# Performance work log

Measured on AMD Instinct MI355X. Metric: run time of the kernel, lower is better.

Reference implementation:

```python
import math, functools
import jax, jax.numpy as jnp
from jax import lax

D_MODEL = 2048
BATCH = 8
SEQ = 4096
DEPTH = 4

GRID_W = 64
CTX_LEN = 256
CHUNK = 128
VW = 2048
H_R = 8
R_DK = 128
R_DV = VW // H_R
H_M = 8
M_DK = 128
M_DV = VW // H_M
R_QK = H_R * R_DK
M_QK = H_M * M_DK
N_GATES = 4 * H_M
IN_SIZES = (R_QK, R_QK, VW, VW, M_QK, M_QK, VW, VW, N_GATES, 2 * D_MODEL)
IN_COLS = 2 * R_QK + 2 * VW + 2 * M_QK + 2 * VW + N_GATES + 2 * D_MODEL
D_FF = 5632
CONV_W = 3
N_MOD = 6
ROPE_BASE = 10000.0
EPS = 1e-6


def rms_norm(x, g):
    xf = x.astype(jnp.float32)
    y = xf * lax.rsqrt(jnp.mean(xf * xf, axis=-1, keepdims=True) + EPS)
    return (y * g.astype(jnp.float32)).astype(x.dtype)


def head_rms(y, g):
    H, d = y.shape[1], y.shape[3]
    y = y * lax.rsqrt(jnp.mean(y * y, axis=-1, keepdims=True) + EPS)
    return y * g.astype(jnp.float32).reshape(H, 1, d)


def modulate(h, shift, scale):
    return h * (1 + scale) + shift


def dwconv(x, w, b):
    T = x.shape[1]
    half = w.shape[0] // 2
    xp = jnp.pad(x, ((0, 0), (half, half), (0, 0)))
    out = b
    for k in range(w.shape[0]):
        out = out + xp[:, k:k + T] * w[k]
    return out


def split_cols(p, sizes):
    offs, o = [], 0
    for s in sizes[:-1]:
        o += s
        offs.append(o)
    return jnp.split(p, offs, axis=-1)


def split_heads(x, h):
    B, T, _ = x.shape
    return x.reshape(B, T, h, -1).transpose(0, 2, 1, 3)


def merge_heads(x):
    B, H, T, d = x.shape
    return x.transpose(0, 2, 1, 3).reshape(B, T, H * d)


def rope_1d(x, pos):
    half = x.shape[-1] // 2
    freqs = ROPE_BASE ** (-jnp.arange(half, dtype=jnp.float32) / half)
    ang = pos[:, None] * freqs[None, :]
    cos, sin = jnp.cos(ang).astype(x.dtype), jnp.sin(ang).astype(x.dtype)
    x1, x2 = x[..., :half], x[..., half:]
    return jnp.concatenate([x1 * cos - x2 * sin, x1 * sin + x2 * cos], axis=-1)


def axial_rope(x, rows, cols):
    half = x.shape[-1] // 2
    return jnp.concatenate([rope_1d(x[..., :half], rows), rope_1d(x[..., half:], cols)], axis=-1)


def to_chunks(a):
    B, H, T = a.shape[:3]
    a = a.reshape((B, H, T // CHUNK, CHUNK) + a.shape[3:])
    return jnp.moveaxis(a, 2, 0)


def from_chunks(a):
    a = jnp.moveaxis(a, 0, 2)
    B, H, N, L = a.shape[:4]
    return a.reshape((B, H, N * L) + a.shape[4:])


def retention_scan(q, k, v, state0, log_gamma):
    q, k, v = (a.astype(jnp.float32) for a in (q, k, v))
    idx = jnp.arange(CHUNK, dtype=jnp.float32)
    lg = log_gamma.astype(jnp.float32)[:, None, None]
    rel = idx[:, None] - idx[None, :]
    intra = jnp.where(rel >= 0, jnp.exp(jnp.maximum(rel, 0.0) * lg), 0.0)
    q_dec = jnp.exp((idx + 1.0)[:, None] * lg)
    k_dec = jnp.exp((CHUNK - 1.0 - idx)[:, None] * lg)
    chunk_dec = jnp.exp(CHUNK * lg)

    def step(S, inp):
        qc, kc, vc = inp
        s = jnp.einsum('bhid,bhjd->bhij', qc, kc) * intra
        y = jnp.einsum('bhij,bhjv->bhiv', s, vc) + jnp.einsum('bhid,bhdv->bhiv', qc * q_dec, S)
        S = chunk_dec * S + jnp.einsum('bhjd,bhjv->bhdv', kc * k_dec, vc)
        return S, y

    S, ys = lax.scan(step, state0, (to_chunks(q), to_chunks(k), to_chunks(v)))
    return from_chunks(ys), S


def mlstm_scan(q, k, v, ig, lf, state0):
    q, k, v = (a.astype(jnp.float32) for a in (q, k, v))
    causal = jnp.tril(jnp.ones((CHUNK, CHUNK), dtype=bool))

    def step(carry, inp):
        C, n, m = carry
        qc, kc, vc, ic, fc = inp
        b = jnp.cumsum(fc, axis=-1)
        d = jnp.where(causal, b[..., :, None] - b[..., None, :] + ic[..., None, :], -jnp.inf)
        inter = b + m[..., None]
        m_t = jnp.maximum(d.max(axis=-1), inter)
        s = jnp.einsum('bhid,bhjd->bhij', qc, kc) * jnp.exp(d - m_t[..., None])
        a = jnp.exp(inter - m_t)
        num = jnp.einsum('bhij,bhjv->bhiv', s, vc) + a[..., None] * jnp.einsum('bhid,bhdv->bhiv', qc, C)
        den = s.sum(axis=-1) + a * jnp.einsum('bhid,bhd->bhi', qc, n)
        h = num / jnp.maximum(jnp.abs(den), jnp.exp(-m_t))[..., None]
        b_end = b[..., -1]
        loc = b_end[..., None] - b + ic
        m_new = jnp.maximum(b_end + m, loc.max(axis=-1))
        w = jnp.exp(loc - m_new[..., None])
        decay = jnp.exp(b_end + m - m_new)
        C = decay[..., None, None] * C + jnp.einsum('bhj,bhjd,bhjv->bhdv', w, kc, vc)
        n = decay[..., None] * n + jnp.einsum('bhj,bhjd->bhd', w, kc)
        return (C, n, m_new), h

    state, hs = lax.scan(step, state0, tuple(to_chunks(a) for a in (q, k, v, ig, lf)))
    return from_chunks(hs), state


def run_bidirectional(scan_f, scan_b, init, ctx_f, lat_f, ctx_b, lat_b):
    rev = lambda xs: tuple(jnp.flip(a, axis=2) for a in xs)
    yc_f, st_f = scan_f(*ctx_f, init)
    yl_f, _ = scan_f(*lat_f, st_f)
    yc_b, st_b = scan_b(*rev(ctx_b), init)
    yl_b, _ = scan_b(*rev(lat_b), st_b)
    return yc_f + jnp.flip(yc_b, axis=2), yl_f + jnp.flip(yl_b, axis=2)


def project_stream(h, w_in, conv_w, conv_b, gate_b, rope_pos):
    B, T, _ = h.shape
    rq, rk, rv, rg, mq, mk, mv, mo, mg, merge = split_cols(h @ w_in, IN_SIZES)
    mqk = jax.nn.silu(dwconv(jnp.concatenate([mq, mk], axis=-1), conv_w, conv_b))
    mq, mk = mqk[..., :M_QK], mqk[..., M_QK:]
    rq = split_heads(rq, H_R) * (R_DK ** -0.5)
    rk = split_heads(rk, H_R)
    if rope_pos is not None:
        rq = axial_rope(rq, *rope_pos)
        rk = axial_rope(rk, *rope_pos)
    ret = (rq, rk, split_heads(rv, H_R))
    gates = (mg.astype(jnp.float32) + gate_b.astype(jnp.float32).reshape(-1))
    gates = gates.reshape(B, T, 4, H_M).transpose(2, 0, 3, 1)
    mq_h = split_heads(mq, H_M) * (M_DK ** -0.5)
    mk_h = split_heads(mk, H_M)
    mv_h = split_heads(mv, H_M)
    ml_f = (mq_h, mk_h, mv_h, gates[0], jax.nn.log_sigmoid(gates[1]))
    ml_b = (mq_h, mk_h, mv_h, gates[2], jax.nn.log_sigmoid(gates[3]))
    return ret, ml_f, ml_b, (rg, mo, merge)


def branch_merge(yr, ym, gates, head_norm_w, w_ret_out, w_mlstm_out, w_o, dtype):
    rg, mo, merge = gates
    yr = merge_heads(head_rms(yr, head_norm_w[0])).astype(dtype) * jax.nn.silu(rg)
    ym = merge_heads(head_rms(ym, head_norm_w[1])).astype(dtype) * jax.nn.sigmoid(mo)
    gr, gm = jnp.split(merge, 2, axis=-1)
    y = jax.nn.sigmoid(gr) * (yr @ w_ret_out) + jax.nn.sigmoid(gm) * (ym @ w_mlstm_out)
    return y @ w_o


def token_mixer(hc, hl, w_in, conv_w, conv_b, gate_b, decay_exp, head_norm_w,
                w_ret_out, w_mlstm_out, w_o, rope_pos, with_ctx_out):
    ret_c, mf_c, mb_c, g_c = project_stream(hc, w_in, conv_w, conv_b, gate_b, None)
    ret_l, mf_l, mb_l, g_l = project_stream(hl, w_in, conv_w, conv_b, gate_b, rope_pos)
    B = hl.shape[0]
    log_gamma = jnp.log1p(-jnp.exp2(-decay_exp.astype(jnp.float32)))
    r_init = jnp.zeros((B, H_R, R_DK, R_DV), jnp.float32)
    yr_c, yr_l = run_bidirectional(functools.partial(retention_scan, log_gamma=log_gamma[0]),
                                   functools.partial(retention_scan, log_gamma=log_gamma[1]),
                                   r_init, ret_c, ret_l, ret_c, ret_l)
    m_init = (jnp.zeros((B, H_M, M_DK, M_DV), jnp.float32),
              jnp.zeros((B, H_M, M_DK), jnp.float32),
              jnp.zeros((B, H_M), jnp.float32))
    ym_c, ym_l = run_bidirectional(mlstm_scan, mlstm_scan, m_init, mf_c, mf_l, mb_c, mb_l)
    out_l = branch_merge(yr_l, ym_l, g_l, head_norm_w, w_ret_out, w_mlstm_out, w_o, hl.dtype)
    out_c = None
    if with_ctx_out:
        out_c = branch_merge(yr_c, ym_c, g_c, head_norm_w, w_ret_out, w_mlstm_out, w_o, hc.dtype)
    return out_c, out_l


def conv_ffn(h, w_up, conv_w, conv_b, w_down):
    u = dwconv(h @ w_up, conv_w, conv_b)
    a, g = jnp.split(u, 2, axis=-1)
    return (jax.nn.silu(a) * g) @ w_down


def setup_inputs(seed: int = 0) -> dict:
    key = jax.random.key(seed)
    ks = jax.random.split(key, 20)
    f32 = jnp.float32
    nrm = lambda k, shape, s: jax.random.normal(k, shape, f32) * s
    gate_base = jnp.stack([jnp.zeros((H_M,), f32), jnp.linspace(3.0, 6.0, H_M, dtype=f32),
                           jnp.zeros((H_M,), f32), jnp.linspace(3.0, 6.0, H_M, dtype=f32)])
    decay_base = 5.0 + jnp.arange(H_R, dtype=f32)
    return {
        'x': nrm(ks[0], (BATCH, SEQ, D_MODEL), 1.0),
        'c': nrm(ks[1], (BATCH, D_MODEL), 1.0),
        'ctx': nrm(ks[2], (BATCH, CTX_LEN, D_MODEL), 1.0),
        'c_ctx': nrm(ks[3], (D_MODEL,), 1.0),
        'w_ada': nrm(ks[4], (DEPTH, D_MODEL, N_MOD * D_MODEL), 0.5 * D_MODEL ** -0.5),
        'b_ada': nrm(ks[5], (DEPTH, N_MOD * D_MODEL), 0.02),
        'norm_w': 1.0 + nrm(ks[6], (DEPTH, 4, D_MODEL), 0.02),
        'w_in': nrm(ks[7], (DEPTH, D_MODEL, IN_COLS), D_MODEL ** -0.5),
        'mlstm_conv_w': nrm(ks[8], (DEPTH, CONV_W, 2 * M_QK), CONV_W ** -0.5),
        'mlstm_conv_b': nrm(ks[9], (DEPTH, 2 * M_QK), 0.02),
        'mlstm_gate_b': gate_base[None] + nrm(ks[10], (DEPTH, 4, H_M), 0.1),
        'ret_decay_exp': decay_base[None, None] + nrm(ks[11], (DEPTH, 2, H_R), 0.1),
        'head_norm_w': 1.0 + nrm(ks[12], (DEPTH, 2, VW), 0.02),
        'w_ret_out': nrm(ks[13], (DEPTH, VW, D_MODEL), VW ** -0.5),
        'w_mlstm_out': nrm(ks[14], (DEPTH, VW, D_MODEL), VW ** -0.5),
        'w_o': nrm(ks[15], (DEPTH, D_MODEL, D_MODEL), D_MODEL ** -0.5),
        'w_up': nrm(ks[16], (DEPTH, D_MODEL, 2 * D_FF), D_MODEL ** -0.5),
        'ffn_conv_w': nrm(ks[17], (DEPTH, CONV_W, 2 * D_FF), CONV_W ** -0.5),
        'ffn_conv_b': nrm(ks[18], (DEPTH, 2 * D_FF), 0.02),
        'w_down': nrm(ks[19], (DEPTH, D_FF, D_MODEL), D_FF ** -0.5),
    }


def reference(x, c, ctx, c_ctx, w_ada, b_ada, norm_w, w_in, mlstm_conv_w, mlstm_conv_b,
              mlstm_gate_b, ret_decay_exp, head_norm_w, w_ret_out, w_mlstm_out, w_o,
              w_up, ffn_conv_w, ffn_conv_b, w_down):
    T = x.shape[1]
    ROWS = T // GRID_W
    rows = jnp.repeat(jnp.arange(ROWS, dtype=jnp.float32), GRID_W)
    cols = jnp.tile(jnp.arange(GRID_W, dtype=jnp.float32), ROWS)
    s_c = jax.nn.silu(c)
    s_cc = jax.nn.silu(c_ctx)
    xl, xc = x, ctx
    for l in range(DEPTH):
        last = l == DEPTH - 1
        sh1, sc1, g1, sh2, sc2, g2 = jnp.split((s_c @ w_ada[l] + b_ada[l])[:, None, :], N_MOD, axis=-1)
        csh1, csc1, cg1, csh2, csc2, cg2 = jnp.split(s_cc @ w_ada[l] + b_ada[l], N_MOD, axis=-1)
        hl = modulate(rms_norm(xl, norm_w[l, 0]), sh1, sc1)
        hc = modulate(rms_norm(xc, norm_w[l, 0]), csh1, csc1)
        out_c, out_l = token_mixer(hc, hl, w_in[l], mlstm_conv_w[l], mlstm_conv_b[l], mlstm_gate_b[l],
                                   ret_decay_exp[l], head_norm_w[l], w_ret_out[l], w_mlstm_out[l], w_o[l],
                                   (rows, cols), not last)
        xl = xl + g1 * rms_norm(out_l, norm_w[l, 1])
        hl = modulate(rms_norm(xl, norm_w[l, 2]), sh2, sc2)
# ... rest of the reference not shown
```

## Files before the change

### kernel.hip

```cpp
#include <hip/hip_runtime.h>
#include <cstdio>
#include <cstdint>

namespace pg8 {
#define PG8_LAS __attribute__((address_space(3)))
typedef unsigned short bf16_t;
typedef short bf16x8 __attribute__((ext_vector_type(8)));
typedef float f32x4 __attribute__((ext_vector_type(4)));
typedef unsigned u32x4 __attribute__((ext_vector_type(4)));
constexpr int BM = 256, BK = 64, HALF = 128, HTB = HALF * BK * 2  , STAGE_BYTES = 8 * HTB, NXCD = 8, WGM = 4;

__host__ __device__ __forceinline__ int lds_byte(int r, int c) { const int st = (r >> 4) * 2 + (c >> 5), rr = r & 15, cc = c & 31, ob = rr * 64 + cc * 2; return st * 1024 + (ob ^ (((ob >> 9) & 1) << 5)); }
__host__ __device__ __forceinline__ void stage_rc(int b, int& R, int& C) { const int st = b / 1024, sb = b % 1024, swz = sb ^ (((sb >> 9) & 1) << 5); R = (st >> 1) * 16 + swz / 64; C = (st & 1) * 32 + (swz % 64) / 2; }
__host__ __device__ __forceinline__ int perm32(int rho) { const int n = rho >> 4, i = rho & 15; return 8 * (i >> 2) + 4 * n + (i & 3); }

struct Unit { int pm, pn, flag; };
struct Gemm { const bf16_t* A; const bf16_t* Bt; int M, N, K; };

struct StaticOrder {
    int nM, nN, nwg, G, c, skip, wgm;
    int sig, xpm, xpn;
    __host__ __device__ void init(int M, int N, int G_, int c_, int skip_ = 0, int wgm_ = WGM) { nM = M / BM; nN = N / BM; nwg = nM * nN; G = G_; c = c_; skip = skip_; wgm = wgm_; sig = 0; xpm = 0; xpn = -1; }
    __host__ __device__ bool next(int i, Unit& u) const {
        const long L = (long)i * G + c; u.flag = (sig && L + G >= nwg) ? 1 : 0;
        if (L >= nwg) { if (xpn >= 0 && L < nwg + G) { u.pm = xpm; u.pn = xpn; u.flag = 2; return true; } return false; }
        int wgid = (int)L; { const int q = nwg / NXCD, r = nwg % NXCD, xcd = wgid % NXCD, off = wgid / NXCD; wgid = (xcd < r ? xcd * (q + 1) : r * (q + 1) + (xcd - r) * q) + off; }
        const int nig = wgm * nN, gid = wgid / nig, fm = gid * wgm, gsz = (nM - fm) < wgm ? (nM - fm) : wgm;
        u.pm = fm + ((wgid % nig) % gsz); u.pn = (wgid % nig) / gsz; if (skip) u.pm += (u.pm >> 4) + 1; return true;
    }
    __device__ __forceinline__ void a_ready(const Unit&) const {}
    __device__ __forceinline__ void done(const Unit&) const {}
};
__device__ __forceinline__ unsigned pk2(float lo, float hi) {
    typedef __bf16 b2_t __attribute__((ext_vector_type(2))); typedef float f2_t __attribute__((ext_vector_type(2)));
    f2_t f = {lo, hi}; b2_t b = __builtin_convertvector(f, b2_t); return __builtin_bit_cast(unsigned, b); }
__device__ __forceinline__ float bflo(unsigned w) { return __uint_as_float(w << 16); }
__device__ __forceinline__ float bfhi(unsigned w) { return __uint_as_float(w & 0xffff0000u); }
typedef float f32x2_t __attribute__((ext_vector_type(2)));
__device__ __forceinline__ f32x2_t sigmoid2(f32x2_t x) { const f32x2_t t = x * -1.4426950408889634f; const f32x2_t d = (f32x2_t){__builtin_amdgcn_exp2f(t.x), __builtin_amdgcn_exp2f(t.y)} + 1.0f;
    return (f32x2_t){__builtin_amdgcn_rcpf(d.x), __builtin_amdgcn_rcpf(d.y)}; }
__device__ __forceinline__ unsigned pk2v(f32x2_t f) { typedef __bf16 b2_t __attribute__((ext_vector_type(2))); return __builtin_bit_cast(unsigned, __builtin_convertvector(f, b2_t)); }

#define PG8_DPP(old, src, ctrl) __builtin_bit_cast(float, __builtin_amdgcn_update_dpp(__builtin_bit_cast(int, (float)(old)), __builtin_bit_cast(int, (float)(src)), (ctrl), 0xf, 0xf, false))
struct EpiPlain {
    static constexpr bool PERM = true, AFTER_DRAIN = false, PERMA = false;
    bf16_t* O; int ldc; unsigned* cnt_lat; unsigned* cnt_ctx;
    __device__ __forceinline__ void operator()(const f32x4 (&acc)[2][2][4][2], const Unit& u, int wr, int wc, int fr, int fq) const {
        const int row0 = u.pm * BM + wr * 64 + fr, col0 = u.pn * BM + wc * 32 + 8 * fq;
#pragma unroll
        for (int ai = 0; ai < 2; ++ai)
#pragma unroll
            for (int m = 0; m < 4; ++m) { bf16_t* rowp = O + (size_t)(row0 + ai * HALF + m * 16) * ldc + col0;
#pragma unroll
                for (int bj = 0; bj < 2; ++bj) { const f32x4 v0 = acc[ai][bj][m][0], v1 = acc[ai][bj][m][1];
                    u32x4 w; w.x = pk2(v0[0], v0[1]); w.y = pk2(v0[2], v0[3]); w.z = pk2(v1[0], v1[1]); w.w = pk2(v1[2], v1[3]);
                    *(u32x4*)(rowp + bj * HALF) = w; } }
        if (u.flag) { asm volatile("s_waitcnt vmcnt(0)" ::: "memory"); __builtin_amdgcn_s_barrier();
            if (wr == 0 && wc == 0 && fr == 0 && fq == 0) { __builtin_amdgcn_fence(__ATOMIC_RELEASE, "agent"); asm volatile("s_waitcnt vmcnt(0)" ::: "memory");
// ... 65 lines not shown
                    for (int m = 0; m < 4; ++m) { float* gp = gates + (size_t)(row0 + ai * HALF + m * 16) * 32 + 8 * fq;
                        *(f32x4*)gp = acc[ai][0][m][0] + g0; *(f32x4*)(gp + 4) = acc[ai][0][m][1] + g1; } }
            return;
        }
        const int col0 = u.pn * BM + wc * 32 + 8 * fq;
        const bool roped = (u.pn < 8) && ((u.pm % 17) != 0);
        const float sc = (u.pn < 4) ? 0.08838834764831845f : 1.0f;
        const int tbase = (u.pm % 17) * 256 - 256 + wr * 64 + fr;
        const int p0 = (wc & 1) * 16 + 4 * fq, blk = wc >> 1;
#pragma unroll
        for (int ai = 0; ai < 2; ++ai) {
#pragma unroll
          for (int mh = 0; mh < 2; ++mh) {
            f32x4 c4v[4], s4v[4];
#pragma unroll
            for (int m = 2 * mh; m < 2 * mh + 2; ++m) { c4v[m] = (f32x4){1.f, 1.f, 1.f, 1.f}; s4v[m] = (f32x4){0.f, 0.f, 0.f, 0.f};
                if (roped) { const int t = tbase + ai * HALF + m * 16; const int pos = blk ? (t & 63) : (t >> 6);
                    c4v[m] = *(const f32x4*)(ropeC + pos * 32 + p0); s4v[m] = *(const f32x4*)(ropeS + pos * 32 + p0); } }
#pragma unroll
            for (int m = 2 * mh; m < 2 * mh + 2; ++m) { bf16_t* rowp = O + (size_t)(row0 + ai * HALF + m * 16) * 8192 + col0;
                const f32x4 c4 = c4v[m], s4 = s4v[m];
#pragma unroll
                for (int bj = 0; bj < 2; ++bj) { f32x4 v0 = acc[ai][bj][m][0] * sc, v1 = acc[ai][bj][m][1] * sc;
                    const f32x4 r0 = (f32x4){v0[0] * c4[0] - v0[1] * s4[0], v0[0] * s4[0] + v0[1] * c4[0], v0[2] * c4[1] - v0[3] * s4[1], v0[2] * s4[1] + v0[3] * c4[1]};
                    const f32x4 r1 = (f32x4){v1[0] * c4[2] - v1[1] * s4[2], v1[0] * s4[2] + v1[1] * c4[2], v1[2] * c4[3] - v1[3] * s4[3], v1[2] * s4[3] + v1[3] * c4[3]};
                    u32x4 w; w.x = pk2(r0[0], r0[1]); w.y = pk2(r0[2], r0[3]); w.z = pk2(r1[0], r1[1]); w.w = pk2(r1[2], r1[3]);
                    *(u32x4*)(rowp + bj * HALF) = w; } }
          }
        }
    }
};
template <bool ACCUM> struct EpiGate {
    static constexpr bool PERM = true, AFTER_DRAIN = false, PERMA = false;
    bf16_t* Y; int ldc; const bf16_t* Gt; int ldg;
    __device__ __forceinline__ void operator()(const f32x4 (&acc)[2][2][4][2], const Unit& u, int wr, int wc, int fr, int fq) const {
        const int row0 = u.pm * BM + wr * 64 + fr, col0 = u.pn * BM + wc * 32 + 8 * fq;
        u32x4 gall[2][4][2];
        if (!ACCUM) {
#pragma unroll
            for (int ai = 0; ai < 2; ++ai)
#pragma unroll
                for (int m = 0; m < 4; ++m)
#pragma unroll
                    for (int bj = 0; bj < 2; ++bj) gall[ai][m][bj] = *(const u32x4*)(Gt + (size_t)(row0 + ai * HALF + m * 16) * ldg + col0 + bj * HALF); }
#pragma unroll
        for (int ai = 0; ai < 2; ++ai) {
            u32x4 gwv[4][2], ywv[4][2];
#pragma unroll
            for (int m = 0; m < 4; ++m)
#pragma unroll
                for (int bj = 0; bj < 2; ++bj) { const size_t row = (size_t)(row0 + ai * HALF + m * 16);
                    if (ACCUM) { gwv[m][bj] = *(const u32x4*)(Gt + row * ldg + col0 + bj * HALF); ywv[m][bj] = *(const u32x4*)(Y + row * ldc + col0 + bj * HALF); }
                    else gwv[m][bj] = gall[ai][m][bj]; }
#pragma unroll
            for (int m = 0; m < 4; ++m) { const size_t row = (size_t)(row0 + ai * HALF + m * 16);
#pragma unroll
                for (int bj = 0; bj < 2; ++bj) { const f32x4 v0 = acc[ai][bj][m][0], v1 = acc[ai][bj][m][1];
                    const u32x4 gw = gwv[m][bj];
                    float o[8] = {v0[0], v0[1], v0[2], v0[3], v1[0], v1[1], v1[2], v1[3]};
                    const float g[8] = {bflo(gw.x), bfhi(gw.x), bflo(gw.y), bfhi(gw.y), bflo(gw.z), bfhi(gw.z), bflo(gw.w), bfhi(gw.w)};
#pragma unroll
                    for (int e = 0; e < 8; ++e) o[e] = o[e] * g[e];
                    bf16_t* yp = Y + row * ldc + col0 + bj * HALF;
                    if (ACCUM) { const u32x4 yw = ywv[m][bj];
                        o[0] += bflo(yw.x); o[1] += bfhi(yw.x); o[2] += bflo(yw.y); o[3] += bfhi(yw.y); o[4] += bflo(yw.z); o[5] += bfhi(yw.z); o[6] += bflo(yw.w); o[7] += bfhi(yw.w); }
                    u32x4 w; w.x = pk2(o[0], o[1]); w.y = pk2(o[2], o[3]); w.z = pk2(o[4], o[5]); w.w = pk2(o[6], o[7]);
                    *(u32x4*)yp = w; } }
        }
    }
};

struct EpiMerge {
    static constexpr bool PERM = true, AFTER_DRAIN = false, PERMA = false;
    bf16_t* Y4; size_t slot; const float* hnw; bf16_t* G; int ldg; const float* SS; int mrows; float eps;
    __device__ __forceinline__ void operator()(const f32x4 (&acc)[2][2][4][2], const Unit& u, int wr, int wc, int fr, int fq) const {
        const int row0 = u.pm * BM + wr * 64 + fr;
        if (u.pn >= 16) {
            const int col0 = u.pn * BM + wc * 32 + 8 * fq;
#pragma unroll
            for (int ai = 0; ai < 2; ++ai)
#pragma unroll
                for (int m = 0; m < 4; ++m) { bf16_t* rowp = G + (size_t)(row0 + ai * HALF + m * 16) * ldg + col0;
#pragma unroll
                    for (int bj = 0; bj < 2; ++bj) { const f32x4 v0 = acc[ai][bj][m][0], v1 = acc[ai][bj][m][1];
                        u32x4 w; w.x = pk2v(sigmoid2(__builtin_shufflevector(v0, v0, 0, 1))); w.y = pk2v(sigmoid2(__builtin_shufflevector(v0, v0, 2, 3)));
                        w.z = pk2v(sigmoid2(__builtin_shufflevector(v1, v1, 0, 1))); w.w = pk2v(sigmoid2(__builtin_shufflevector(v1, v1, 2, 3)));
                        *(u32x4*)(rowp + bj * HALF) = w; } }
            return;
        }
        const int br = u.pn >> 3, hh = u.pn & 7, col0 = hh * BM + wc * 32 + 8 * fq;
        bf16_t* Yn = Y4 + (size_t)(2 * br) * slot;
        f32x4 hw[2][2];
#pragma unroll
        for (int bj = 0; bj < 2; ++bj) { hw[bj][0] = *(const f32x4*)(hnw + br * 2048 + col0 + bj * HALF); hw[bj][1] = *(const f32x4*)(hnw + br * 2048 + col0 + bj * HALF + 4); }
        auto half_tile = [&](auto BR) {
#pragma unroll
        for (int am = 0; am < 4; ++am) { const int ai = am >> 1;
            u32x4 yv[2][2]; float ssv[2];
#pragma unroll
            for (int mm = 0; mm < 2; ++mm) { const int m = 2 * (am & 1) + mm; ssv[mm] = SS[(size_t)(br * 8 + hh) * mrows + row0 + ai * HALF + m * 16];
#pragma unroll
// ... 422 lines not shown
    const int nd = n0 + (lane & 31);
    const int sc = mode == 1 ? w1_src(nd) : (mode == 2 ? w2_src(nd) : (mode == 3 ? ((nd & 128) ? FF + 128 * (nd >> 8) + (nd & 127) : 128 * (nd >> 8) + (nd & 127)) : nd));
    float wv[64];
    { const float* wp = W + (size_t)(k0 + (lane >> 5)) * N + (sc >= 0 ? sc : 0);
#pragma unroll
      for (int i = 0; i < 64; ++i) wv[i] = __builtin_nontemporal_load(gptr(wp + (size_t)(2 * i) * N)); }
#pragma unroll
    for (int i = 0; i < 64; ++i) { const int kk = 2 * i + (lane >> 5); scr[kk * 33 + (lane & 31)] = sc >= 0 ? wv[i] : 0.f; }
    LDS_WAIT(); asm volatile("" ::: "memory");
    const int c = lane & 15;
#pragma unroll
    for (int j = 0; j < 8; ++j) { const int n = (lane >> 4) + 4 * j; const LAS float* s = scr + (8 * c) * 33 + n;
        u32x4 o; o.x = pk2(s[0 * 33], s[1 * 33]); o.y = pk2(s[2 * 33], s[3 * 33]); o.z = pk2(s[4 * 33], s[5 * 33]); o.w = pk2(s[6 * 33], s[7 * 33]);
        *(u32x4*)(WT + (size_t)(n0 + n) * K + k0 + 8 * c) = o; }
    LDS_WAIT(); asm volatile("" ::: "memory");
}
constexpr int CV_I0 = 16 * 264, CV_I1 = CV_I0 + 16 * 256, CV_I2 = CV_I1 + 1024, CV_I3 = CV_I2 + 1024, CV_I4 = CV_I3 + 1024, CV_I5 = CV_I4 + 16 * 352, CV_I6 = CV_I5 + 44 * 64;
__device__ __forceinline__ void convert_weights(const Ctx& C, int l, int lo, int hi, int iw, int nw) {
    LAS float* scr = (LAS float*)(C.lds + C.wave * 17408);
    if (iw < 0) return;
    const float* w_in = C.inp(7) + (size_t)l * DM * INC;
    const float* w_ro = C.inp(13) + (size_t)l * DM * DM; const float* w_mo = C.inp(14) + (size_t)l * DM * DM; const float* w_o = C.inp(15) + (size_t)l * DM * DM;
    const float* w_up = C.inp(16) + (size_t)l * DM * UPN; const float* w_dn = C.inp(19) + (size_t)l * FF * DM;
    constexpr int I0 = CV_I0, I1 = CV_I1, I2 = CV_I2, I3 = CV_I3, I4 = CV_I4, I5 = CV_I5;
    for (int it = lo + iw; it < hi; it += nw) {
        if (it < I0) tr_item(w_in, DM, INC, (bf16*)(C.ws + WS_W1T), 1, scr, it, 264, C.lane);
        else if (it < I1) tr_item(w_in, DM, INC, (bf16*)(C.ws + WS_W2T), 2, scr, it - I0, 256, C.lane);
        else if (it < I2) tr_item(w_ro, DM, DM, (bf16*)(C.ws + WS_WRO), 0, scr, it - I1, 64, C.lane);
        else if (it < I3) tr_item(w_mo, DM, DM, (bf16*)(C.ws + WS_WMO), 0, scr, it - I2, 64, C.lane);
        else if (it < I4) tr_item(w_o, DM, DM, (bf16*)(C.ws + WS_WO), 0, scr, it - I3, 64, C.lane);
        else if (it < I5) tr_item(w_up, DM, UPN, (bf16*)(C.ws + WS_WUT), 3, scr, it - I4, 352, C.lane);
        else tr_item(w_dn, FF, DM, (bf16*)(C.ws + WS_WDT), 0, scr, it - I5, 64, C.lane);
    }
}
template <bool UPD, bool MKH>
__device__ __forceinline__ void rn_phase(const Ctx& C, int skip_ctx, const float* xin_lat, const float* xin_ctx, float* xout_lat, float* xout_ctx, const bf16* OUT,
                                         const float* modu, int g_idx, const float* nw_post, const float* modh, int sh_idx, int sc_idx, const float* nw_pre, bf16* Hout,
                                         unsigned* cnt_lat = nullptr, unsigned tgt_lat = 0, unsigned* cnt_ctx = nullptr, unsigned tgt_ctx = 0) {
    LAS float* TAB = (LAS float*)C.lds;
    const int b = C.vcu >> 5, cl = C.vcu & 31;
    __syncthreads();
#pragma unroll
    for (int k = 0; k < 2; ++k) { const int idx = C.tid + NTHR * k, set = idx >> 9, col = (idx & 511) * 4, mi = set ? NB : b;
        if (UPD) { const f32x4 g = *(const f32x4*)(modu + (size_t)mi * MODW + g_idx * DM + col), nw = *(const f32x4*)(nw_post + col); *(LAS f32x4*)(TAB + (set * 3 + 0) * DM + col) = g * nw; }
        if (MKH) { const f32x4 nw = *(const f32x4*)(nw_pre + col), sh = *(const f32x4*)(modh + (size_t)mi * MODW + sh_idx * DM + col), sc = *(const f32x4*)(modh + (size_t)mi * MODW + sc_idx * DM + col);
            *(LAS f32x4*)(TAB + (set * 3 + 1) * DM + col) = nw * (sc + 1.0f); *(LAS f32x4*)(TAB + (set * 3 + 2) * DM + col) = sh; } }
    __syncthreads();
    auto run = [&](const bool isctx, const int t0, const int ts, const int n) {
        auto row_of = [&](int i, size_t& xoff) { const int t = t0 + i * ts; xoff = isctx ? ((size_t)b * CTXL + t) * DM : ((size_t)b * SEQ + t) * DM; return b * TT + (isctx ? t : CTXL + t); };
        auto load_row = [&](int i, f32x4 (&xv)[8], u32x2 (&ow)[8]) { size_t xo_; const int r = row_of(i, xo_); const float* xi = (isctx ? xin_ctx : xin_lat) + xo_;
#pragma unroll
            for (int j = 0; j < 8; ++j) { xv[j] = __builtin_nontemporal_load(gptr((const f32x4*)(xi + 4 * C.lane + 256 * j))); if (UPD) ow[j] = __builtin_nontemporal_load(gptr((const u32x2*)(OUT + (size_t)r * DM + 4 * C.lane + 256 * j))); } };
        auto process = [&](int i, f32x4 (&xv)[8], u32x2 (&ow)[8]) {
            size_t xoff; const int r = row_of(i, xoff);
            LAS const float* tb = TAB + (isctx ? 3 * DM : 0) + 4 * C.lane;
            if (UPD) {
                f32x4 ov[8]; float ss = 0.f;
#pragma unroll
                for (int j = 0; j < 8; ++j) { const u32x2 w = ow[j];
                    ov[j] = (f32x4){bflo(w.x), bfhi(w.x), bflo(w.y), bfhi(w.y)}; ss += (ov[j][0] * ov[j][0] + ov[j][1] * ov[j][1]) + (ov[j][2] * ov[j][2] + ov[j][3] * ov[j][3]); }
                const float r1 = __builtin_amdgcn_rsqf(wave_sum(ss) * (1.0f / DM) + EPSN);
                float* xo = (isctx ? xout_ctx : xout_lat) + xoff;
#pragma unroll
                for (int j = 0; j < 8; ++j) { const int col = 4 * C.lane + 256 * j; const f32x4 gn = *(LAS const f32x4*)(tb + 256 * j);
                    xv[j] = xv[j] + gn * (ov[j] * r1); __builtin_nontemporal_store(xv[j], gptr((f32x4*)(xo + col))); }
            }
// ... 353 lines not shown
#endif
#ifndef DOUBLE_MASK
#define DOUBLE_MASK 0u
#endif
constexpr int CV_TF0 = 0, CV_TF1 = 4500, CV_TG1 = CV_I3, CV_TK = CV_I5;
#define TAILCV(lo, hi) if (l + 1 < NLAYER && C.G == 256) { __syncthreads(); refresh(C); const int ci_ = BX - 64; convert_weights(C, l + 1, (lo), (hi), ci_ >= 0 ? ci_ * NWAVES + C.wave : -1, 192 * NWAVES); } \
                       else if (l + 1 < NLAYER) { __syncthreads(); refresh(C); convert_weights(C, l + 1, (lo), (hi), C.vcu * NWAVES + C.wave, C.G * NWAVES); }
#define BX ((C.vcu & 31) * 8 + (C.vcu >> 5))
#define RUN(n) refresh(C); if ((PHASE_MASK >> (n)) & 1u)
#define DUP(n, ...) if ((DOUBLE_MASK >> (n)) & 1u) { __syncthreads(); refresh(C); __VA_ARGS__; }
__device__ __forceinline__ void refresh(Ctx& C) {
    asm volatile("" : "+v"(C.tid)); asm volatile("" : "+s"(C.vcu)); C.lane = C.tid & 63;
}
#define GRID_BAR() do { XcdBarrier b2_ = bar; asm volatile("" : "+s"(b2_.bar), "+s"(b2_.x)); xcd_barrier(b2_); } while (0)
constexpr int WGM_NARROW = 4;
constexpr bool GEMM_SP2 = true, GEMM_ALIGN = true;
struct Params { const float* in[20]; float* out; unsigned char* ws; };
__global__ void __launch_bounds__(NTHR, 2) fwd_kernel(Params prm) {
    extern __shared__ __attribute__((aligned(16))) unsigned char lds_raw[];
    Ctx C;
    C.lds = (LAS unsigned char*)lds_raw;
    C.tid = threadIdx.x; C.lane = C.tid & 63; C.wave = __builtin_amdgcn_readfirstlane(C.tid >> 6);
    C.G = 256; { const int bx = blockIdx.x; C.vcu = (bx % 8) * (C.G / 8) + bx / 8; }
    C.out = prm.out; C.ws = prm.ws;
    volatile LAS unsigned* MISC = (volatile LAS unsigned*)(C.lds + MISC_OFF);
    if (C.tid < 16) MISC[C.tid] = 0u;
    __syncthreads();
    XcdBarrier bar = xcd_barrier_post((unsigned*)(C.ws + WS_CTL), MISC + 8);
    unsigned char* ws = C.ws;
    const float* MOD = (const float*)(ws + WS_MOD);
    bf16* Hb = (bf16*)(ws + WS_H);
    float* XC = (float*)(ws + WS_XC);

    RUN(0) mod_phase(C, 0, 1, C.vcu, C.G); RUN(1) rope_table(C); __syncthreads(); RUN(2) convert_weights(C, 0, 0, CV_I4, C.vcu * NWAVES + C.wave, C.G * NWAVES);
    DUP(2, convert_weights(C, 0, 0, CV_I4, C.vcu * NWAVES + C.wave, C.G * NWAVES))
    DUP(0, mod_phase(C, 0, 1, C.vcu, C.G))
    GRID_BAR();
    RUN(3) rn_phase<false, true>(C, 0, C.inp(0), C.inp(2), nullptr, nullptr, nullptr, nullptr, 0, nullptr, MOD, 0, 1, C.inp(6), Hb);
    DUP(3, rn_phase<false, true>(C, 0, C.inp(0), C.inp(2), nullptr, nullptr, nullptr, nullptr, 0, nullptr, MOD, 0, 1, C.inp(6), Hb))
    GRID_BAR();

    for (int l = 0; l < NLAYER; ++l) {
        const float* MODl = MOD + (size_t)l * 9 * MODW;
        const int lastl = (l == NLAYER - 1) ? 1 : 0;
        const int MG = lastl ? NB * SEQ : MROWS;
        RUN(4) { pg8::Gemm g{Hb, (const bf16*)(ws + WS_W1T), MROWS, N1, DM}; pg8::StaticOrder S; S.init(MROWS, N1, C.G, BX);
          pg8::EpiProj1 E{(bf16*)(ws + WS_PROJ), (float*)(ws + WS_GATES), C.inp(10) + (size_t)l * 32, (const float*)(ws + WS_ROPE), (const float*)(ws + WS_ROPE) + 2048,
                           (bf16*)(ws + WS_MQK), (bf16*)(ws + WS_RAWQ), C.inp(8) + (size_t)l * 3 * 2048, C.inp(9) + (size_t)l * 2048, (LAS float*)(C.lds + PBUF_OFF)};
          pg8::gemm_phase<pg8::EpiProj1, pg8::StaticOrder, GEMM_ALIGN, GEMM_SP2>(C.lds, g, S, E, C.tid); }
        DUP(4, { pg8::Gemm g{Hb, (const bf16*)(ws + WS_W1T), MROWS, N1, DM}; pg8::StaticOrder S; S.init(MROWS, N1, C.G, BX);
          pg8::EpiProj1 E{(bf16*)(ws + WS_PROJ), (float*)(ws + WS_GATES), C.inp(10) + (size_t)l * 32, (const float*)(ws + WS_ROPE), (const float*)(ws + WS_ROPE) + 2048,
                           (bf16*)(ws + WS_MQK), (bf16*)(ws + WS_RAWQ), C.inp(8) + (size_t)l * 3 * 2048, C.inp(9) + (size_t)l * 2048, (LAS float*)(C.lds + PBUF_OFF)};
          pg8::gemm_phase<pg8::EpiProj1, pg8::StaticOrder, GEMM_ALIGN, GEMM_SP2>(C.lds, g, S, E, C.tid); })
        { __syncthreads(); refresh(C); const int ci_ = BX - 136; const int iw_ = ci_ >= 0 ? ci_ * NWAVES + C.wave : -1;
          convert_weights(C, l, CV_I5, CV_I6, iw_, 120 * NWAVES);
          if (l > 0) convert_weights(C, l, CV_I3, CV_I4, iw_, 120 * NWAVES); }
        GRID_BAR();
        RUN(5) conv_gate_phase(C, l);
        DUP(5, conv_gate_phase(C, l))
        GRID_BAR();
        RUN(6) scan_phase(C, l, bar);
        DUP(6, scan_phase(C, l, bar))
        GRID_BAR();
        RUN(7) { pg8::Gemm g{Hb, (const bf16*)(ws + WS_W2T), MROWS, N2, DM}; pg8::StaticOrder S; S.init(MG, N2, C.G, BX, lastl);
          pg8::EpiMerge E{(bf16*)(ws + WS_Y4), (size_t)MROWS * DM, C.inp(12) + (size_t)l * 2 * DM, (bf16*)(ws + WS_PROJ), LDP, (const float*)(ws + WS_SS), MROWS, EPSN};
          pg8::gemm_phase<pg8::EpiMerge, pg8::StaticOrder, true, GEMM_SP2>(C.lds, g, S, E, C.tid); }
        GRID_BAR();
        RUN(9) { pg8::Gemm g{(const bf16*)(ws + WS_Y4), (const bf16*)(ws + WS_WRO), MROWS, DM, DM}; pg8::StaticOrder S; S.init(MG, DM, C.G, BX, lastl, WGM_NARROW);
          pg8::EpiGate<false> E{(bf16*)(ws + WS_Y4 + SLOT), DM, (const bf16*)(ws + WS_PROJ) + 4096, LDP};
          pg8::gemm_phase<pg8::EpiGate<false>, pg8::StaticOrder, GEMM_ALIGN, GEMM_SP2>(C.lds, g, S, E, C.tid); }
        RUN(10) { pg8::Gemm g{(const bf16*)(ws + WS_Y4 + 2 * SLOT), (const bf16*)(ws + WS_WMO), MROWS, DM, DM}; pg8::StaticOrder S; S.init(MG, DM, C.G, BX, lastl, WGM_NARROW);
          pg8::EpiGate<true> E{(bf16*)(ws + WS_Y4 + SLOT), DM, (const bf16*)(ws + WS_PROJ) + 6144, LDP};
          pg8::gemm_phase<pg8::EpiGate<true>, pg8::StaticOrder, GEMM_ALIGN, GEMM_SP2>(C.lds, g, S, E, C.tid); }
        DUP(9, { pg8::Gemm g{(const bf16*)(ws + WS_Y4), (const bf16*)(ws + WS_WRO), MROWS, DM, DM}; pg8::StaticOrder S; S.init(MG, DM, C.G, BX, lastl, WGM_NARROW);
          pg8::EpiGate<false> E{(bf16*)(ws + WS_Y4 + SLOT), DM, (const bf16*)(ws + WS_PROJ) + 4096, LDP};
          pg8::gemm_phase<pg8::EpiGate<false>, pg8::StaticOrder, GEMM_ALIGN, GEMM_SP2>(C.lds, g, S, E, C.tid); }; __syncthreads(); refresh(C); { pg8::Gemm g{(const bf16*)(ws + WS_Y4 + 2 * SLOT), (const bf16*)(ws + WS_WMO), MROWS, DM, DM}; pg8::StaticOrder S; S.init(MG, DM, C.G, BX, lastl, WGM_NARROW);
          pg8::EpiGate<true> E{(bf16*)(ws + WS_Y4 + SLOT), DM, (const bf16*)(ws + WS_PROJ) + 6144, LDP};
          pg8::gemm_phase<pg8::EpiGate<true>, pg8::StaticOrder, GEMM_ALIGN, GEMM_SP2>(C.lds, g, S, E, C.tid); })
        { __syncthreads(); refresh(C); const int ci_ = BX - 64;
          if (l + 1 < NLAYER && ci_ >= 0) { mod_phase(C, l + 1, 1, ci_, 192); __syncthreads(); refresh(C); }
          const int iw_ = ci_ >= 0 ? ci_ * NWAVES + C.wave : -1;
          convert_weights(C, l, CV_I4, CV_I5, iw_, 192 * NWAVES);
          if (l + 1 < NLAYER) convert_weights(C, l + 1, CV_TF0, CV_TF1, iw_, 192 * NWAVES); }
        GRID_BAR();
        RUN(11) { pg8::Gemm g{(const bf16*)(ws + WS_Y4 + SLOT), (const bf16*)(ws + WS_WO), MROWS, DM, DM}; pg8::StaticOrder S; S.init(MG, DM, C.G, BX, lastl, WGM_NARROW);
          pg8::EpiPlain E{(bf16*)(ws + WS_Y4 + 3 * SLOT), DM, nullptr, nullptr};
          pg8::gemm_phase<pg8::EpiPlain, pg8::StaticOrder, GEMM_ALIGN, GEMM_SP2>(C.lds, g, S, E, C.tid); }
        DUP(11, { pg8::Gemm g{(const bf16*)(ws + WS_Y4 + SLOT), (const bf16*)(ws + WS_WO), MROWS, DM, DM}; pg8::StaticOrder S; S.init(MG, DM, C.G, BX, lastl, WGM_NARROW);
          pg8::EpiPlain E{(bf16*)(ws + WS_Y4 + 3 * SLOT), DM, nullptr, nullptr};
          pg8::gemm_phase<pg8::EpiPlain, pg8::StaticOrder, GEMM_ALIGN, GEMM_SP2>(C.lds, g, S, E, C.tid); })
        TAILCV(CV_TF1, CV_TG1)
        GRID_BAR();
        RUN(12) rn_phase<true, true>(C, lastl, l == 0 ? C.inp(0) : C.out, l == 0 ? C.inp(2) : XC, C.out, XC, (const bf16*)(ws + WS_Y4 + 3 * SLOT),
                             MODl, 2, C.inp(6) + ((size_t)l * 4 + 1) * DM, MODl, 3, 4, C.inp(6) + ((size_t)l * 4 + 2) * DM, Hb);
        GRID_BAR();
        RUN(13) { pg8::Gemm g{Hb, (const bf16*)(ws + WS_WUT), MROWS, UPN, DM}; pg8::StaticOrder S; S.init(MG, UPN, C.G, BX, lastl);
          pg8::EpiConvAct E{(bf16*)(ws + WS_ACT), (bf16*)(ws + WS_RAW), C.inp(17) + (size_t)l * 3 * UPN, C.inp(18) + (size_t)l * UPN, (LAS float*)(C.lds + PBUF_OFF), FF, UPN};
          pg8::gemm_phase<pg8::EpiConvAct, pg8::StaticOrder, true, GEMM_SP2>(C.lds, g, S, E, C.tid); }
        DUP(13, { pg8::Gemm g{Hb, (const bf16*)(ws + WS_WUT), MROWS, UPN, DM}; pg8::StaticOrder S; S.init(MG, UPN, C.G, BX, lastl);
          pg8::EpiConvAct E{(bf16*)(ws + WS_ACT), (bf16*)(ws + WS_RAW), C.inp(17) + (size_t)l * 3 * UPN, C.inp(18) + (size_t)l * UPN, (LAS float*)(C.lds + PBUF_OFF), FF, UPN};
          pg8::gemm_phase<pg8::EpiConvAct, pg8::StaticOrder, true, GEMM_SP2>(C.lds, g, S, E, C.tid); })
        GRID_BAR();
        RUN(14) conv_fix_phase(C, l);
        GRID_BAR();
        unsigned* const ctl = (unsigned*)(ws + WS_CTL);
        RUN(15) { pg8::Gemm g{(const bf16*)(ws + WS_ACT), (const bf16*)(ws + WS_WDT), MROWS, DM, FF}; pg8::StaticOrder S; S.init(NB * SEQ, DM, C.G, BX, 1, WGM_NARROW);
          if (!lastl) { S.sig = 1; if ((C.vcu & 31) < 8) { S.xpm = 17 * (C.vcu >> 5); S.xpn = C.vcu & 31; } }
          pg8::EpiPlain E{(bf16*)(ws + WS_OUTF), DM, ctl + 4096, ctl + 4352 + 64 * (C.vcu >> 5)};
          pg8::gemm_phase<pg8::EpiPlain, pg8::StaticOrder, GEMM_ALIGN, GEMM_SP2>(C.lds, g, S, E, C.tid); }
        if (lastl) GRID_BAR();
        if (l + 1 < NLAYER) {
            RUN(16) rn_phase<true, true>(C, 0, C.out, XC, C.out, XC, (const bf16*)(ws + WS_OUTF), MODl, 5, C.inp(6) + ((size_t)l * 4 + 3) * DM,
                                 MODl + 9 * MODW, 0, 1, C.inp(6) + ((size_t)(l + 1) * 4) * DM, Hb, ctl + 4096, 256u * (unsigned)(l + 1), ctl + 4352 + 64 * (C.vcu >> 5), 8u * (unsigned)(l + 1));
            GRID_BAR();
        } else {
            RUN(16) rn_phase<true, false>(C, 1, C.out, XC, C.out, XC, (const bf16*)(ws + WS_OUTF), MODl, 5, C.inp(6) + ((size_t)l * 4 + 3) * DM, nullptr, 0, 0, nullptr, nullptr);
        }
    }
}

extern "C" void kernel_launch(void* const* d_in, const int* in_sizes, int n_in, void* d_out, int out_size, void* d_ws, size_t ws_size, hipStream_t stream) {
    static int grid = 0;
    if (grid == 0) {
        if (n_in != 20 || ws_size < WS_END) { fprintf(stderr, "kernel_launch: need 20 inputs and >= %zu bytes of workspace (got %d, %zu)\n", (size_t)WS_END, n_in, ws_size); grid = -1; return; }
        int dev = 0, cus = 0, per_cu = 0;
        if (hipGetDevice(&dev) != hipSuccess || hipDeviceGetAttribute(&cus, hipDeviceAttributeMultiprocessorCount, dev) != hipSuccess) { grid = -1; return; }
        if (hipFuncSetAttribute((const void*)fwd_kernel, hipFuncAttributeMaxDynamicSharedMemorySize, LDS_BYTES) != hipSuccess) { fprintf(stderr, "kernel_launch: hipFuncSetAttribute failed\n"); grid = -1; return; }
        if (hipOccupancyMaxActiveBlocksPerMultiprocessor(&per_cu, (const void*)fwd_kernel, NTHR, LDS_BYTES) != hipSuccess || per_cu < 1) { fprintf(stderr, "kernel_launch: occupancy query says %d blocks per CU\n", per_cu); (void)hipGetLastError(); grid = -1; return; }
        grid = cus;
        if (grid != 256) { fprintf(stderr, "kernel_launch: built for 256 CUs (one scan unit per workgroup, mid-phase grid barrier); this device has %d\n", cus); grid = -1; return; }
    }
    if (grid < 0) return;
    (void)in_sizes; (void)out_size;
    if (hipMemsetAsync((char*)d_ws + WS_CTL, 0, CTL_ZERO_BYTES, stream) != hipSuccess) return;
    Params p{};
    for (int i = 0; i < 20; ++i) p.in[i] = (const float*)d_in[i];
    p.out = (float*)d_out; p.ws = (unsigned char*)d_ws;
    hipLaunchKernelGGL(fwd_kernel, dim3(grid), dim3(NTHR), LDS_BYTES, stream, p);
// ... 2 lines not shown
```

Measured before the change: 22.54 ms.

## Replace grid barrier before output projection with counter-based dataflow waits

The gated branch-merge GEMMs now run over latent tiles with the context tile handled as an extra per-CU unit. Each accumulating epilogue bumps an atomic completion counter, and the output projection waits only on those counters instead of a full grid barrier. The output projection is split into a latent-only CU group and a context CU group, the mod_phase for all layers is hoisted to the start, and next-layer weight conversion moves to after the up-projection. This removes one grid-wide barrier and the duplicated phases, at the cost of spin-wait and atomic overhead and a more delicate partitioning that could load-balance poorly.

```diff
diff --git a/kernel.hip b/kernel.hip
--- a/kernel.hip
+++ b/kernel.hip
@@ -19,11 +19,12 @@
 
 struct StaticOrder {
     int nM, nN, nwg, G, c, skip, wgm;
+    int base, lim;
     int sig, xpm, xpn;
-    __host__ __device__ void init(int M, int N, int G_, int c_, int skip_ = 0, int wgm_ = WGM) { nM = M / BM; nN = N / BM; nwg = nM * nN; G = G_; c = c_; skip = skip_; wgm = wgm_; sig = 0; xpm = 0; xpn = -1; }
+    __host__ __device__ void init(int M, int N, int G_, int c_, int skip_ = 0, int wgm_ = WGM) { nM = M / BM; nN = N / BM; nwg = nM * nN; G = G_; c = c_; skip = skip_; wgm = wgm_; sig = 0; xpm = 0; xpn = -1; base = 0; lim = 0x7fffffff; }
     __host__ __device__ bool next(int i, Unit& u) const {
-        const long L = (long)i * G + c; u.flag = (sig && L + G >= nwg) ? 1 : 0;
-        if (L >= nwg) { if (xpn >= 0 && L < nwg + G) { u.pm = xpm; u.pn = xpn; u.flag = 2; return true; } return false; }
+        const long L = (long)base + (long)i * G + c; u.flag = (sig && L + G >= nwg) ? 1 : 0;
+        if (L >= nwg || L >= lim) { if (xpn >= 0 && L >= nwg && L < nwg + G) { u.pm = xpm; u.pn = xpn; u.flag = sig ? 2 : 0; return true; } return false; }
         int wgid = (int)L; { const int q = nwg / NXCD, r = nwg % NXCD, xcd = wgid % NXCD, off = wgid / NXCD; wgid = (xcd < r ? xcd * (q + 1) : r * (q + 1) + (xcd - r) * q) + off; }
         const int nig = wgm * nN, gid = wgid / nig, fm = gid * wgm, gsz = (nM - fm) < wgm ? (nM - fm) : wgm;
         u.pm = fm + ((wgid % nig) % gsz); u.pn = (wgid % nig) / gsz; if (skip) u.pm += (u.pm >> 4) + 1; return true;
@@ -155,7 +156,7 @@
 };
 template <bool ACCUM> struct EpiGate {
     static constexpr bool PERM = true, AFTER_DRAIN = false, PERMA = false;
-    bf16_t* Y; int ldc; const bf16_t* Gt; int ldg;
+    bf16_t* Y; int ldc; const bf16_t* Gt; int ldg; unsigned* cnt_lat; unsigned* cnt_ctx;
     __device__ __forceinline__ void operator()(const f32x4 (&acc)[2][2][4][2], const Unit& u, int wr, int wc, int fr, int fq) const {
         const int row0 = u.pm * BM + wr * 64 + fr, col0 = u.pn * BM + wc * 32 + 8 * fq;
         u32x4 gall[2][4][2];
@@ -190,6 +191,9 @@
                     u32x4 w; w.x = pk2(o[0], o[1]); w.y = pk2(o[2], o[3]); w.z = pk2(o[4], o[5]); w.w = pk2(o[6], o[7]);
                     *(u32x4*)yp = w; } }
         }
+        if (ACCUM && u.flag) { asm volatile("s_waitcnt vmcnt(0)" ::: "memory"); __builtin_amdgcn_s_barrier();
+            if (wr == 0 && wc == 0 && fr == 0 && fq == 0) { __builtin_amdgcn_fence(__ATOMIC_RELEASE, "agent"); asm volatile("s_waitcnt vmcnt(0)" ::: "memory");
+                (void)__hip_atomic_fetch_add(u.flag == 1 ? cnt_lat : cnt_ctx, 1u, __ATOMIC_RELAXED, __HIP_MEMORY_SCOPE_AGENT); } }
     }
 };
 
@@ -678,6 +682,11 @@
         else if (it < I5) tr_item(w_up, DM, UPN, (bf16*)(C.ws + WS_WUT), 3, scr, it - I4, 352, C.lane);
         else tr_item(w_dn, FF, DM, (bf16*)(C.ws + WS_WDT), 0, scr, it - I5, 64, C.lane);
     }
+}
+__device__ __forceinline__ void wait_count(const Ctx& C, unsigned* p, unsigned tgt) {
+    if (C.tid == 0) { unsigned sp = 0u; while (xb_ld(p) < tgt) { __builtin_amdgcn_s_sleep(2); if (++sp > (1u << 22)) break; }
+        __builtin_amdgcn_fence(__ATOMIC_ACQUIRE, "agent"); asm volatile("s_waitcnt vmcnt(0)" ::: "memory"); }
+    __syncthreads();
 }
 template <bool UPD, bool MKH>
 __device__ __forceinline__ void rn_phase(const Ctx& C, int skip_ctx, const float* xin_lat, const float* xin_ctx, float* xout_lat, float* xout_ctx, const bf16* OUT,
@@ -1097,9 +1106,9 @@
     bf16* Hb = (bf16*)(ws + WS_H);
     float* XC = (float*)(ws + WS_XC);
 
-    RUN(0) mod_phase(C, 0, 1, C.vcu, C.G); RUN(1) rope_table(C); __syncthreads(); RUN(2) convert_weights(C, 0, 0, CV_I4, C.vcu * NWAVES + C.wave, C.G * NWAVES);
+    RUN(0) mod_phase(C, 0, NLAYER, C.vcu, C.G); RUN(1) rope_table(C); __syncthreads(); RUN(2) convert_weights(C, 0, 0, CV_I4, C.vcu * NWAVES + C.wave, C.G * NWAVES);
     DUP(2, convert_weights(C, 0, 0, CV_I4, C.vcu * NWAVES + C.wave, C.G * NWAVES))
-    DUP(0, mod_phase(C, 0, 1, C.vcu, C.G))
+    DUP(0, mod_phase(C, 0, NLAYER, C.vcu, C.G))
     GRID_BAR();
     RUN(3) rn_phase<false, true>(C, 0, C.inp(0), C.inp(2), nullptr, nullptr, nullptr, nullptr, 0, nullptr, MOD, 0, 1, C.inp(6), Hb);
     DUP(3, rn_phase<false, true>(C, 0, C.inp(0), C.inp(2), nullptr, nullptr, nullptr, nullptr, 0, nullptr, MOD, 0, 1, C.inp(6), Hb))
@@ -1118,7 +1127,7 @@
                            (bf16*)(ws + WS_MQK), (bf16*)(ws + WS_RAWQ), C.inp(8) + (size_t)l * 3 * 2048, C.inp(9) + (size_t)l * 2048, (LAS float*)(C.lds + PBUF_OFF)};
           pg8::gemm_phase<pg8::EpiProj1, pg8::StaticOrder, GEMM_ALIGN, GEMM_SP2>(C.lds, g, S, E, C.tid); })
         { __syncthreads(); refresh(C); const int ci_ = BX - 136; const int iw_ = ci_ >= 0 ? ci_ * NWAVES + C.wave : -1;
-          convert_weights(C, l, CV_I5, CV_I6, iw_, 120 * NWAVES);
+          convert_weights(C, l, CV_I4, CV_I6, iw_, 120 * NWAVES);
           if (l > 0) convert_weights(C, l, CV_I3, CV_I4, iw_, 120 * NWAVES); }
         GRID_BAR();
         RUN(5) conv_gate_phase(C, l);
@@ -1131,30 +1140,28 @@
           pg8::EpiMerge E{(bf16*)(ws + WS_Y4), (size_t)MROWS * DM, C.inp(12) + (size_t)l * 2 * DM, (bf16*)(ws + WS_PROJ), LDP, (const float*)(ws + WS_SS), MROWS, EPSN};
           pg8::gemm_phase<pg8::EpiMerge, pg8::StaticOrder, true, GEMM_SP2>(C.lds, g, S, E, C.tid); }
         GRID_BAR();
-        RUN(9) { pg8::Gemm g{(const bf16*)(ws + WS_Y4), (const bf16*)(ws + WS_WRO), MROWS, DM, DM}; pg8::StaticOrder S; S.init(MG, DM, C.G, BX, lastl, WGM_NARROW);
-          pg8::EpiGate<false> E{(bf16*)(ws + WS_Y4 + SLOT), DM, (const bf16*)(ws + WS_PROJ) + 4096, LDP};
+        unsigned* const ctl = (unsigned*)(ws + WS_CTL);
+        const int bb = C.vcu >> 5, clx = C.vcu & 31; const bool ctxcu = !lastl && clx < 8;
+        RUN(9) { pg8::Gemm g{(const bf16*)(ws + WS_Y4), (const bf16*)(ws + WS_WRO), MROWS, DM, DM}; pg8::StaticOrder S; S.init(NB * SEQ, DM, C.G, BX, 1, WGM_NARROW);
+          pg8::EpiGate<false> E{(bf16*)(ws + WS_Y4 + SLOT), DM, (const bf16*)(ws + WS_PROJ) + 4096, LDP, nullptr, nullptr};
           pg8::gemm_phase<pg8::EpiGate<false>, pg8::StaticOrder, GEMM_ALIGN, GEMM_SP2>(C.lds, g, S, E, C.tid); }
-        RUN(10) { pg8::Gemm g{(const bf16*)(ws + WS_Y4 + 2 * SLOT), (const bf16*)(ws + WS_WMO), MROWS, DM, DM}; pg8::StaticOrder S; S.init(MG, DM, C.G, BX, lastl, WGM_NARROW);
-          pg8::EpiGate<true> E{(bf16*)(ws + WS_Y4 + SLOT), DM, (const bf16*)(ws + WS_PROJ) + 6144, LDP};
+        RUN(10) { pg8::Gemm g{(const bf16*)(ws + WS_Y4 + 2 * SLOT), (const bf16*)(ws + WS_WMO), MROWS, DM, DM}; pg8::StaticOrder S; S.init(NB * SEQ, DM, C.G, BX, 1, WGM_NARROW); if (!lastl) S.sig = 1;
+          pg8::EpiGate<true> E{(bf16*)(ws + WS_Y4 + SLOT), DM, (const bf16*)(ws + WS_PROJ) + 6144, LDP, ctl + 5120, ctl + 5376 + 64 * bb};
           pg8::gemm_phase<pg8::EpiGate<true>, pg8::StaticOrder, GEMM_ALIGN, GEMM_SP2>(C.lds, g, S, E, C.tid); }
-        DUP(9, { pg8::Gemm g{(const bf16*)(ws + WS_Y4), (const bf16*)(ws + WS_WRO), MROWS, DM, DM}; pg8::StaticOrder S; S.init(MG, DM, C.G, BX, lastl, WGM_NARROW);
-          pg8::EpiGate<false> E{(bf16*)(ws + WS_Y4 + SLOT), DM, (const bf16*)(ws + WS_PROJ) + 4096, LDP};
-          pg8::gemm_phase<pg8::EpiGate<false>, pg8::StaticOrder, GEMM_ALIGN, GEMM_SP2>(C.lds, g, S, E, C.tid); }; __syncthreads(); refresh(C); { pg8::Gemm g{(const bf16*)(ws + WS_Y4 + 2 * SLOT), (const bf16*)(ws + WS_WMO), MROWS, DM, DM}; pg8::StaticOrder S; S.init(MG, DM, C.G, BX, lastl, WGM_NARROW);
-          pg8::EpiGate<true> E{(bf16*)(ws + WS_Y4 + SLOT), DM, (const bf16*)(ws + WS_PROJ) + 6144, LDP};
-          pg8::gemm_phase<pg8::EpiGate<true>, pg8::StaticOrder, GEMM_ALIGN, GEMM_SP2>(C.lds, g, S, E, C.tid); })
-        { __syncthreads(); refresh(C); const int ci_ = BX - 64;
-          if (l + 1 < NLAYER && ci_ >= 0) { mod_phase(C, l + 1, 1, ci_, 192); __syncthreads(); refresh(C); }
-          const int iw_ = ci_ >= 0 ? ci_ * NWAVES + C.wave : -1;
-          convert_weights(C, l, CV_I4, CV_I5, iw_, 192 * NWAVES);
-          if (l + 1 < NLAYER) convert_weights(C, l + 1, CV_TF0, CV_TF1, iw_, 192 * NWAVES); }
-        GRID_BAR();
-        RUN(11) { pg8::Gemm g{(const bf16*)(ws + WS_Y4 + SLOT), (const bf16*)(ws + WS_WO), MROWS, DM, DM}; pg8::StaticOrder S; S.init(MG, DM, C.G, BX, lastl, WGM_NARROW);
+        RUN(9) { pg8::Gemm g{(const bf16*)(ws + WS_Y4), (const bf16*)(ws + WS_WRO), MROWS, DM, DM}; pg8::StaticOrder S; S.init(0, DM, C.G, BX, 0, WGM_NARROW); if (ctxcu) { S.sig = 1; S.xpm = 17 * bb; S.xpn = clx; }
+          pg8::EpiGate<false> E{(bf16*)(ws + WS_Y4 + SLOT), DM, (const bf16*)(ws + WS_PROJ) + 4096, LDP, nullptr, nullptr};
+          pg8::gemm_phase<pg8::EpiGate<false>, pg8::StaticOrder, GEMM_ALIGN, GEMM_SP2>(C.lds, g, S, E, C.tid); }
+        RUN(10) { pg8::Gemm g{(const bf16*)(ws + WS_Y4 + 2 * SLOT), (const bf16*)(ws + WS_WMO), MROWS, DM, DM}; pg8::StaticOrder S; S.init(0, DM, C.G, BX, 0, WGM_NARROW); if (ctxcu) { S.sig = 1; S.xpm = 17 * bb; S.xpn = clx; }
+          pg8::EpiGate<true> E{(bf16*)(ws + WS_Y4 + SLOT), DM, (const bf16*)(ws + WS_PROJ) + 6144, LDP, ctl + 5120, ctl + 5376 + 64 * bb};
+          pg8::gemm_phase<pg8::EpiGate<true>, pg8::StaticOrder, GEMM_ALIGN, GEMM_SP2>(C.lds, g, S, E, C.tid); }
+        if (lastl) GRID_BAR();
+        else { refresh(C); wait_count(C, ctl + 5120, 256u * (unsigned)(l + 1)); if (ctxcu) wait_count(C, ctl + 5376 + 64 * bb, 8u * (unsigned)(l + 1)); }
+        RUN(11) { pg8::Gemm g{(const bf16*)(ws + WS_Y4 + SLOT), (const bf16*)(ws + WS_WO), MROWS, DM, DM}; pg8::StaticOrder S;
+          if (lastl) S.init(NB * SEQ, DM, C.G, BX, 1, WGM_NARROW);
+          else if (!ctxcu) { S.init(NB * SEQ, DM, 192, bb + 8 * (clx - 8), 1, WGM_NARROW); S.lim = 960; }
+          else { S.init(NB * SEQ, DM, 64, bb + 8 * clx, 1, WGM_NARROW); S.base = 960; S.xpm = 17 * bb; S.xpn = clx; }
           pg8::EpiPlain E{(bf16*)(ws + WS_Y4 + 3 * SLOT), DM, nullptr, nullptr};
           pg8::gemm_phase<pg8::EpiPlain, pg8::StaticOrder, GEMM_ALIGN, GEMM_SP2>(C.lds, g, S, E, C.tid); }
-        DUP(11, { pg8::Gemm g{(const bf16*)(ws + WS_Y4 + SLOT), (const bf16*)(ws + WS_WO), MROWS, DM, DM}; pg8::StaticOrder S; S.init(MG, DM, C.G, BX, lastl, WGM_NARROW);
-          pg8::EpiPlain E{(bf16*)(ws + WS_Y4 + 3 * SLOT), DM, nullptr, nullptr};
-          pg8::gemm_phase<pg8::EpiPlain, pg8::StaticOrder, GEMM_ALIGN, GEMM_SP2>(C.lds, g, S, E, C.tid); })
-        TAILCV(CV_TF1, CV_TG1)
         GRID_BAR();
         RUN(12) rn_phase<true, true>(C, lastl, l == 0 ? C.inp(0) : C.out, l == 0 ? C.inp(2) : XC, C.out, XC, (const bf16*)(ws + WS_Y4 + 3 * SLOT),
                              MODl, 2, C.inp(6) + ((size_t)l * 4 + 1) * DM, MODl, 3, 4, C.inp(6) + ((size_t)l * 4 + 2) * DM, Hb);
@@ -1165,10 +1172,10 @@
         DUP(13, { pg8::Gemm g{Hb, (const bf16*)(ws + WS_WUT), MROWS, UPN, DM}; pg8::StaticOrder S; S.init(MG, UPN, C.G, BX, lastl);
           pg8::EpiConvAct E{(bf16*)(ws + WS_ACT), (bf16*)(ws + WS_RAW), C.inp(17) + (size_t)l * 3 * UPN, C.inp(18) + (size_t)l * UPN, (LAS float*)(C.lds + PBUF_OFF), FF, UPN};
           pg8::gemm_phase<pg8::EpiConvAct, pg8::StaticOrder, true, GEMM_SP2>(C.lds, g, S, E, C.tid); })
+        if (l + 1 < NLAYER) { __syncthreads(); refresh(C); const int ci_ = BX - 96; convert_weights(C, l + 1, 0, CV_I3, ci_ >= 0 ? ci_ * NWAVES + C.wave : -1, 160 * NWAVES); }
         GRID_BAR();
         RUN(14) conv_fix_phase(C, l);
         GRID_BAR();
-        unsigned* const ctl = (unsigned*)(ws + WS_CTL);
         RUN(15) { pg8::Gemm g{(const bf16*)(ws + WS_ACT), (const bf16*)(ws + WS_WDT), MROWS, DM, FF}; pg8::StaticOrder S; S.init(NB * SEQ, DM, C.G, BX, 1, WGM_NARROW);
           if (!lastl) { S.sig = 1; if ((C.vcu & 31) < 8) { S.xpm = 17 * (C.vcu >> 5); S.xpn = C.vcu & 31; } }
           pg8::EpiPlain E{(bf16*)(ws + WS_OUTF), DM, ctl + 4096, ctl + 4352 + 64 * (C.vcu >> 5)};
```

Measured after the change: 22.49 ms. Within noise of the previous version (-0.2%).
